# Kernel tuning notes

Measured on AMD Instinct MI355X. Metric: run time of the kernel, lower is better.

The kernel has to match this reference:

```python
"""Hybrid decoder trunk: DEPTH layers with parallel head groups (Hymba-style).

Each layer: RMSNorm -> ONE combined input projection whose columns are split into
  [diff-attention q | k | v | RG-LRU x-branch | RG-LRU gate-branch]
  head group A: causal differential attention (4 heads, partial rotary on first 1/4 of head dims)
  head group B: Griffin recurrent block (width-4 causal depthwise conv -> RG-LRU scan, times GeLU gate)
  group outputs concatenated -> ONE output projection -> residual add.
Then RMSNorm -> squared-ReLU MLP -> residual add, then a Gemma-3n style per-layer
input embedding: sigmoid(gate(RMSNorm(h))) * (p[l] @ W) added to the residual.
Final RMSNorm.

Inputs: x (BATCH, SEQ, D_MODEL) f32, p (DEPTH, BATCH, SEQ, 256) f32,
positions (BATCH, SEQ) int32, stacked per-layer weights with leading DEPTH axis.
Output: (BATCH, SEQ, D_MODEL).
"""
import math
import jax, jax.numpy as jnp
from jax import lax

D_MODEL = 1024
BATCH = 16
SEQ = 2048
DEPTH = 4

ATTN_WIDTH = D_MODEL // 2
RNN_WIDTH = D_MODEL - ATTN_WIDTH
DIFF_HEAD_DIM = 64
N_DIFF_HEADS = ATTN_WIDTH // (2 * DIFF_HEAD_DIM)
V_HEAD_DIM = 2 * DIFF_HEAD_DIM
ROT_DIM = DIFF_HEAD_DIM // 4
ROPE_THETA = 500000.0
LRU_BLOCK = 64
N_LRU_BLOCKS = RNN_WIDTH // LRU_BLOCK
CONV_WIDTH = 4
LRU_C = 8.0
D_FF = 4 * D_MODEL
PLE_DIM = 256
Q_BLOCK = 128
EPS = 1e-6
IN_WIDTH = 3 * ATTN_WIDTH + 2 * RNN_WIDTH


def rms_norm(x, g):
    xf = x.astype(jnp.float32)
    y = xf * lax.rsqrt(jnp.mean(xf * xf, axis=-1, keepdims=True) + EPS)
    return (y * g.astype(jnp.float32)).astype(x.dtype)


def partial_rope(x, positions):
    half = ROT_DIM // 2
    inv_freq = ROPE_THETA ** (-jnp.arange(half, dtype=jnp.float32) * 2.0 / ROT_DIM)
    ang = positions.astype(jnp.float32)[..., None] * inv_freq
    cos = jnp.cos(ang)[:, :, None, None, :]
    sin = jnp.sin(ang)[:, :, None, None, :]
    xr = x[..., :ROT_DIM].astype(jnp.float32)
    x1, x2 = xr[..., :half], xr[..., half:]
    rot = jnp.concatenate([x1 * cos - x2 * sin, x2 * cos + x1 * sin], axis=-1)
    return jnp.concatenate([rot.astype(x.dtype), x[..., ROT_DIM:]], axis=-1)


def diff_attention(q, k, v, lam):
    B, S = q.shape[0], q.shape[1]
    nb = S // Q_BLOCK
    scale = DIFF_HEAD_DIM ** -0.5
    qb = q.reshape(B, nb, Q_BLOCK, N_DIFF_HEADS, 2, DIFF_HEAD_DIM).transpose(1, 0, 2, 3, 4, 5)
    q_idx = jnp.arange(S).reshape(nb, Q_BLOCK)
    k_idx = jnp.arange(S)

    def block(args):
        q_blk, qi = args
        s = jnp.einsum('bqhcd,bkhcd->bhcqk', q_blk, k).astype(jnp.float32) * scale
        mask = qi[:, None] >= k_idx[None, :]
        s = jnp.where(mask, s, -jnp.inf)
        pr = jax.nn.softmax(s, axis=-1)
        attn = pr[:, :, 0] - lam * pr[:, :, 1]
        return jnp.einsum('bhqk,bkhe->bqhe', attn.astype(v.dtype), v)

    out = lax.map(block, (qb, q_idx))
    return out.transpose(1, 0, 2, 3, 4).reshape(B, S, N_DIFF_HEADS, V_HEAD_DIM)


def causal_depthwise_conv(x, w, b):
    y = lax.conv_general_dilated(
        x, w[:, None, :].astype(x.dtype), window_strides=(1,),
        padding=[(CONV_WIDTH - 1, 0)],
        dimension_numbers=('NWC', 'WIO', 'NWC'),
        feature_group_count=x.shape[-1])
    return y + b


def rg_lru(x, w_a, b_a, w_x, b_x, lam_param):
    B, S, _ = x.shape
    xb = x.reshape(B, S, N_LRU_BLOCKS, LRU_BLOCK)
    r = jax.nn.sigmoid((jnp.einsum('bsgi,gij->bsgj', xb, w_a).reshape(B, S, RNN_WIDTH) + b_a).astype(jnp.float32))
    i = jax.nn.sigmoid((jnp.einsum('bsgi,gij->bsgj', xb, w_x).reshape(B, S, RNN_WIDTH) + b_x).astype(jnp.float32))
    log_a = -LRU_C * r * jax.nn.softplus(-lam_param.astype(jnp.float32))
    a = jnp.exp(log_a)
    b = jnp.sqrt(-jnp.expm1(2.0 * log_a)) * (i * x.astype(jnp.float32))

    def combine(left, right):
        a_l, b_l = left
        a_r, b_r = right
        return a_l * a_r, a_r * b_l + b_r

    _, h = lax.associative_scan(combine, (a, b), axis=1)
    return h.astype(x.dtype)


def setup_inputs(seed: int = 0) -> dict:
    key = jax.random.key(seed)
    ks = jax.random.split(key, 24)
    f32 = jnp.float32
    nrm = lambda k, shape, s: jax.random.normal(k, shape, f32) * s
    gain = lambda k, shape: 1.0 + 0.05 * jax.random.normal(k, shape, f32)
    a0 = jax.random.uniform(ks[15], (DEPTH, RNN_WIDTH), f32, 0.9, 0.999)
    s0 = a0 ** (1.0 / LRU_C)
    lru_lambda = jnp.log(s0) - jnp.log1p(-s0)
    positions = jnp.broadcast_to(jnp.arange(SEQ, dtype=jnp.int32)[None, :], (BATCH, SEQ))
    return {
        'x': nrm(ks[0], (BATCH, SEQ, D_MODEL), 1.0),
        'p': nrm(ks[1], (DEPTH, BATCH, SEQ, PLE_DIM), 1.0),
        'positions': positions,
        'w_in': nrm(ks[2], (DEPTH, D_MODEL, IN_WIDTH), D_MODEL ** -0.5),
        'w_out': nrm(ks[3], (DEPTH, D_MODEL, D_MODEL), D_MODEL ** -0.5),
        'g_mix': gain(ks[4], (DEPTH, D_MODEL)),
        'g_subln': gain(ks[5], (DEPTH, V_HEAD_DIM)),
        'lam_q': nrm(ks[6], (DEPTH, 2, DIFF_HEAD_DIM), 0.1),
        'lam_k': nrm(ks[7], (DEPTH, 2, DIFF_HEAD_DIM), 0.1),
        'conv_w': nrm(ks[8], (DEPTH, CONV_WIDTH, RNN_WIDTH), CONV_WIDTH ** -0.5),
        'conv_b': nrm(ks[9], (DEPTH, RNN_WIDTH), 0.01),
        'w_gate_a': nrm(ks[10], (DEPTH, N_LRU_BLOCKS, LRU_BLOCK, LRU_BLOCK), LRU_BLOCK ** -0.5),
        'b_gate_a': nrm(ks[11], (DEPTH, RNN_WIDTH), 0.01),
        'w_gate_x': nrm(ks[12], (DEPTH, N_LRU_BLOCKS, LRU_BLOCK, LRU_BLOCK), LRU_BLOCK ** -0.5),
        'b_gate_x': nrm(ks[13], (DEPTH, RNN_WIDTH), 0.01),
        'lru_lambda': lru_lambda,
        'g_mlp': gain(ks[14], (DEPTH, D_MODEL)),
        'w_mlp_in': nrm(ks[16], (DEPTH, D_MODEL, D_FF), D_MODEL ** -0.5),
        'w_mlp_out': nrm(ks[17], (DEPTH, D_FF, D_MODEL), D_FF ** -0.5),
        'g_ple': gain(ks[18], (DEPTH, D_MODEL)),
        'w_ple_gate': nrm(ks[19], (DEPTH, D_MODEL, D_MODEL), D_MODEL ** -0.5),
        'w_ple_proj': nrm(ks[20], (DEPTH, PLE_DIM, D_MODEL), PLE_DIM ** -0.5),
        'g_final': gain(ks[21], (D_MODEL,)),
    }


def reference(x, p, positions, w_in, w_out, g_mix, g_subln, lam_q, lam_k, conv_w, conv_b,
              w_gate_a, b_gate_a, w_gate_x, b_gate_x, lru_lambda, g_mlp, w_mlp_in, w_mlp_out,
              g_ple, w_ple_gate, w_ple_proj, g_final):
    B, S, _ = x.shape
    h = x
    A, R = ATTN_WIDTH, RNN_WIDTH
    for l in range(DEPTH):
        hn = rms_norm(h, g_mix[l])
        proj = hn @ w_in[l]
        q, k, v, xr, gr = jnp.split(proj, [A, 2 * A, 3 * A, 3 * A + R], axis=-1)
        q = partial_rope(q.reshape(B, S, N_DIFF_HEADS, 2, DIFF_HEAD_DIM), positions)
        k = partial_rope(k.reshape(B, S, N_DIFF_HEADS, 2, DIFF_HEAD_DIM), positions)
        v = v.reshape(B, S, N_DIFF_HEADS, V_HEAD_DIM)
        lam_init = 0.8 - 0.6 * math.exp(-0.3 * l)
        dots = jnp.sum(lam_q[l].astype(jnp.float32) * lam_k[l].astype(jnp.float32), axis=-1)
        lam = jnp.exp(dots[0]) - jnp.exp(dots[1]) + lam_init
        o = diff_attention(q, k, v, lam)
        o = (rms_norm(o, g_subln[l]) * (1.0 - lam_init)).reshape(B, S, A)
        xc = causal_depthwise_conv(xr, conv_w[l], conv_b[l])
        y = rg_lru(xc, w_gate_a[l], b_gate_a[l], w_gate_x[l], b_gate_x[l], lru_lambda[l])
        y = y * jax.nn.gelu(gr)
        h = h + jnp.concatenate([o, y], axis=-1) @ w_out[l]
        hm = rms_norm(h, g_mlp[l])
        h = h + jnp.square(jax.nn.relu(hm @ w_mlp_in[l])) @ w_mlp_out[l]
        gate = jax.nn.sigmoid(rms_norm(h, g_ple[l]) @ w_ple_gate[l])
        h = h + gate * (p[l] @ w_ple_proj[l])
    return rms_norm(h, g_final)
```

## Files before the change

kernel.hip:

```cpp
#include <hip/hip_runtime.h>
#include <cstdio>
#include <cstdint>
__device__ __forceinline__ int tid_opaque() { int t = threadIdx.x; asm volatile("" : "+v"(t)); return t; }
namespace pg8 {
#define PG8_LAS __attribute__((address_space(3)))
typedef unsigned short bf16_t;
typedef short bf16x8 __attribute__((ext_vector_type(8)));
typedef float f32x4 __attribute__((ext_vector_type(4)));
typedef unsigned u32x4 __attribute__((ext_vector_type(4)));
constexpr int BM = 256, BK = 64, HALF = 128, HTB = HALF * BK * 2  , STAGE_BYTES = 8 * HTB, NXCD = 8, WGM = 8;

__host__ __device__ __forceinline__ int lds_byte(int r, int c) { const int st = (r >> 4) * 2 + (c >> 5), rr = r & 15, cc = c & 31, ob = rr * 64 + cc * 2; return st * 1024 + (ob ^ (((ob >> 9) & 1) << 5)); }
__host__ __device__ __forceinline__ void stage_rc(int b, int& R, int& C) { const int st = b / 1024, sb = b % 1024, swz = sb ^ (((sb >> 9) & 1) << 5); R = (st >> 1) * 16 + swz / 64; C = (st & 1) * 32 + (swz % 64) / 2; }
__host__ __device__ __forceinline__ int perm32(int rho) { const int n = rho >> 4, i = rho & 15; return 8 * (i >> 2) + 4 * n + (i & 3); }

struct Unit { int pm, pn; };
struct Gemm { const bf16_t* A; const bf16_t* Bt; int M, N, K; };

struct StaticOrder {
    int nM, nN, nwg, G, c;
    __host__ __device__ void init(int M, int N, int G_, int c_) { nM = M / BM; nN = N / BM; nwg = nM * nN; G = G_; c = c_; }
    __host__ __device__ bool next(int i, Unit& u) const {
        const long L = (long)i * G + c; if (L >= nwg) return false;
        int wgid = (int)L; { const int q = nwg / NXCD, r = nwg % NXCD, xcd = wgid % NXCD, off = wgid / NXCD; wgid = (xcd < r ? xcd * (q + 1) : r * (q + 1) + (xcd - r) * q) + off; }
// ... 48 lines not shown
        float rs[8]; row_rs8(rs, ssq, row0, fq);
        if (rope) {
            int ps[8];
#pragma unroll
            for (int i = 0; i < 8; ++i) ps[i] = pos[row0 + (i >> 2) * HALF + (i & 3) * 16];
            const bool mine = fq < 2; const float sgn = (fq == 0) ? -1.f : 1.f;
            const float invf[8] = {1.0f, 0.1939227432012558f, 0.03760603070259094f, 0.007292664609849453f, 0.0014142135623842478f, 0.00027424818836152554f, 5.3182957344688475e-05f, 1.0313385246263351e-05f};
#pragma unroll
            for (int ai = 0; ai < 2; ++ai)
#pragma unroll
                for (int m = 0; m < 4; ++m) { const int row = row0 + ai * HALF + m * 16; const float r = rs[ai * 4 + m] * sc; const float pf = (float)ps[ai * 4 + m];
                    bf16_t* rowp = O + (size_t)row * ldc + col0;
                    float c[8], sn[8];
#pragma unroll
                    for (int e = 0; e < 8; ++e) { const float rev = __builtin_amdgcn_fractf((pf * invf[e]) * 0.15915494309189535f); c[e] = mine ? __builtin_amdgcn_cosf(rev) : 1.f; sn[e] = mine ? __builtin_amdgcn_sinf(rev) * sgn : 0.f; }
#pragma unroll
                    for (int bj = 0; bj < 2; ++bj) { f32x4 v0 = acc[ai][bj][m][0] * r, v1 = acc[ai][bj][m][1] * r; f32x4 p0, p1;
#pragma unroll
                        for (int e = 0; e < 4; ++e) { p0[e] = __shfl_xor(v0[e], 16); p1[e] = __shfl_xor(v1[e], 16); }
#pragma unroll
                        for (int e = 0; e < 4; ++e) { v0[e] = v0[e] * c[e] + p0[e] * sn[e]; v1[e] = v1[e] * c[4 + e] + p1[e] * sn[4 + e]; }
                        *(u32x4*)(rowp + bj * HALF) = pack8(v0, v1); } }
        } else {
#pragma unroll
            for (int ai = 0; ai < 2; ++ai)
#pragma unroll
                for (int m = 0; m < 4; ++m) { const int row = row0 + ai * HALF + m * 16; const float r = rs[ai * 4 + m] * sc;
                    bf16_t* rowp = O + (size_t)row * ldc + col0;
#pragma unroll
                    for (int bj = 0; bj < 2; ++bj) *(u32x4*)(rowp + bj * HALF) = pack8(acc[ai][bj][m][0] * r, acc[ai][bj][m][1] * r); }
        }
    }
};
struct EpiRes {
    static constexpr bool PERM = true, AFTER_DRAIN = false;
    const float* Hin; float* H; bf16_t* XB; float* ssq;
    __device__ __forceinline__ void operator()(const f32x4 (&acc)[2][2][4][2], const Unit& u, int wr, int wc, int fr, int fq) const {
        const int row0 = u.pm * BM + wr * 64 + fr, col0 = u.pn * BM + wc * 32 + 8 * fq;
#pragma unroll
        for (int ai = 0; ai < 2; ++ai) {
            f32x4 hv[4][2][2];
#pragma unroll
            for (int m = 0; m < 4; ++m)
#pragma unroll
                for (int bj = 0; bj < 2; ++bj) { const float* hp = Hin + (size_t)(row0 + ai * HALF + m * 16) * DMODEL + col0 + bj * HALF; hv[m][bj][0] = *(const f32x4*)hp; hv[m][bj][1] = *(const f32x4*)(hp + 4); }
#pragma unroll
            for (int m = 0; m < 4; ++m) { const int row = row0 + ai * HALF + m * 16; float part = 0.f;
#pragma unroll
                for (int bj = 0; bj < 2; ++bj) { float* hp = H + (size_t)row * DMODEL + col0 + bj * HALF;
                    const f32x4 h0 = hv[m][bj][0] + acc[ai][bj][m][0], h1 = hv[m][bj][1] + acc[ai][bj][m][1];
                    *(f32x4*)hp = h0; *(f32x4*)(hp + 4) = h1; part += sumsq8(h0, h1);
                    *(u32x4*)(XB + (size_t)row * DMODEL + col0 + bj * HALF) = pack8(h0, h1); }
                part += __shfl_xor(part, 16); part += __shfl_xor(part, 32);
                if (fq == 0) ssq[(size_t)row * 16 + u.pn * 4 + wc] = part; }
            asm volatile("" ::: "memory"); }
    }
};
struct EpiMlpIn {
    static constexpr bool PERM = true, AFTER_DRAIN = false;
    bf16_t* O; int ldc; const float* ssq;
    __device__ __forceinline__ void operator()(const f32x4 (&acc)[2][2][4][2], const Unit& u, int wr, int wc, int fr, int fq) const {
        const int row0 = u.pm * BM + wr * 64 + fr, col0 = u.pn * BM + wc * 32 + 8 * fq;
        float rs[8]; row_rs8(rs, ssq, row0, fq);
#pragma unroll
        for (int ai = 0; ai < 2; ++ai)
#pragma unroll
            for (int m = 0; m < 4; ++m) { const int row = row0 + ai * HALF + m * 16; const float r = rs[ai * 4 + m];
                bf16_t* rowp = O + (size_t)row * ldc + col0;
#pragma unroll
                for (int bj = 0; bj < 2; ++bj) { f32x4 v0 = acc[ai][bj][m][0] * r, v1 = acc[ai][bj][m][1] * r;
#pragma unroll
                    for (int e = 0; e < 4; ++e) { const float a = fmaxf(v0[e], 0.f), b = fmaxf(v1[e], 0.f); v0[e] = a * a; v1[e] = b * b; }
                    *(u32x4*)(rowp + bj * HALF) = pack8(v0, v1); } }
    }
};
struct EpiPle {
    static constexpr bool PERM = true, AFTER_DRAIN = false;
    float* H; bf16_t* XBo; const float* ssq_in; float* ssq_out; const bf16_t* PP;
    __device__ __forceinline__ void operator()(const f32x4 (&acc)[2][2][4][2], const Unit& u, int wr, int wc, int fr, int fq) const {
        const int row0 = u.pm * BM + wr * 64 + fr, col0 = u.pn * BM + wc * 32 + 8 * fq;
#pragma unroll
        for (int ai = 0; ai < 2; ++ai) {
          float rs[4];
          { f32x4 p[4];
#pragma unroll
            for (int i = 0; i < 4; ++i) p[i] = *(const f32x4*)(ssq_in + (size_t)(row0 + ai * HALF + i * 16) * 16 + 4 * fq);
#pragma unroll
            for (int i = 0; i < 4; ++i) { float s = (p[i][0] + p[i][1]) + (p[i][2] + p[i][3]); s += __shfl_xor(s, 16); s += __shfl_xor(s, 32); rs[i] = __builtin_amdgcn_rsqf(s * (1.0f / DMODEL) + RMS_EPS); } }
#pragma unroll
          for (int mh = 0; mh < 2; ++mh) {
            f32x4 hv[2][2][2]; u32x4 pw[2][2];
#pragma unroll
            for (int mm = 0; mm < 2; ++mm)
#pragma unroll
                for (int bj = 0; bj < 2; ++bj) { const size_t off = (size_t)(row0 + ai * HALF + (2 * mh + mm) * 16) * DMODEL + col0 + bj * HALF; hv[mm][bj][0] = *(const f32x4*)(H + off); hv[mm][bj][1] = *(const f32x4*)(H + off + 4); pw[mm][bj] = *(const u32x4*)(PP + off); }
#pragma unroll
            for (int mm = 0; mm < 2; ++mm) { const int m = 2 * mh + mm; const int row = row0 + ai * HALF + m * 16; const float r = rs[m]; float part = 0.f;
#pragma unroll
                for (int bj = 0; bj < 2; ++bj) { float* hp = H + (size_t)row * DMODEL + col0 + bj * HALF; const u32x4 w = pw[mm][bj];
                    const f32x4 p0 = {bf_lo(w.x), bf_hi(w.x), bf_lo(w.y), bf_hi(w.y)}, p1 = {bf_lo(w.z), bf_hi(w.z), bf_lo(w.w), bf_hi(w.w)};
                    f32x4 g0 = acc[ai][bj][m][0] * r, g1 = acc[ai][bj][m][1] * r;
#pragma unroll
                    for (int e = 0; e < 4; ++e) { g0[e] = __builtin_amdgcn_rcpf(1.f + __builtin_amdgcn_exp2f(-1.4426950408889634f * g0[e])); g1[e] = __builtin_amdgcn_rcpf(1.f + __builtin_amdgcn_exp2f(-1.4426950408889634f * g1[e])); }
                    const f32x4 h0 = hv[mm][bj][0] + g0 * p0, h1 = hv[mm][bj][1] + g1 * p1;
                    *(f32x4*)hp = h0; *(f32x4*)(hp + 4) = h1; part += sumsq8(h0, h1);
                    *(u32x4*)(XBo + (size_t)row * DMODEL + col0 + bj * HALF) = pack8(h0, h1); }
                part += __shfl_xor(part, 16); part += __shfl_xor(part, 32);
                if (fq == 0) ssq_out[(size_t)row * 16 + u.pn * 4 + wc] = part; }
            asm volatile("" ::: "memory"); } }
    }
};

template <class Epi, class Sched, bool ALIGN_EPI = false, bool SP2 = false>
__device__ __forceinline__ void gemm_phase(PG8_LAS unsigned char* lds, const Gemm g, const Sched& S, const Epi& E) {
    const int tid = tid_opaque(), wid = __builtin_amdgcn_readfirstlane(tid >> 6), lane = tid & 63, wr = wid >> 2, wc = wid & 3, fr = lane & 15, fq = lane >> 4;
    const int K = g.K, nt = K / BK;
    unsigned voffA[2], voffB[2];
#pragma unroll
    for (int i = 0; i < 2; ++i) { int R, C; stage_rc(tid * 16 + i * 8192, R, C); const int Rb = Epi::PERM ? ((R & ~31) + perm32(R & 31)) : R;
        voffA[i] = (unsigned)(R * K + C) * 2u; voffB[i] = (unsigned)(Rb * K + C) * 2u; }
    const size_t kstep = (size_t)(BK * 2);
    const size_t hstep = (size_t)HALF * K * 2;
    const size_t tstep = 2 * hstep;
    const unsigned ldsw = (unsigned)wid * 1024u;
    const int aoff = lds_byte(wr * 64 + fr, fq * 8), boff = lds_byte(wc * 32 + fr, fq * 8);
#define PG8_SA(b, h) (((b) * 2 + (h)) * HTB)
#define PG8_SB(b, h) ((4 + (b) * 2 + (h)) * HTB)
#define PG8_STAGE(bufoff, gbase, voff) do { _Pragma("unroll") for (int _i = 0; _i < 2; ++_i) \
        __builtin_amdgcn_global_load_lds((const unsigned*)((const char*)(gbase) + (voff)[_i]), (PG8_LAS unsigned*)(lds + (bufoff) + ldsw + _i * 8192), 16, 0, 0); } while (0)
#define PG8_LDA(dst, b, h) do { _Pragma("unroll") for (int m = 0; m < 4; ++m) _Pragma("unroll") for (int k = 0; k < 2; ++k) dst[m][k] = *(const PG8_LAS bf16x8*)(lds + PG8_SA(b, h) + aoff + m * 2048 + k * 1024); } while (0)
#define PG8_LDB(dst, b, h) do { _Pragma("unroll") for (int n = 0; n < 2; ++n) _Pragma("unroll") for (int k = 0; k < 2; ++k) dst[n][k] = *(const PG8_LAS bf16x8*)(lds + PG8_SB(b, h) + boff + n * 2048 + k * 1024); } while (0)
#define PG8_MMA(ai, bj, At, Bt) do { __builtin_amdgcn_s_setprio(1); _Pragma("unroll") for (int m = 0; m < 4; ++m) _Pragma("unroll") for (int n = 0; n < 2; ++n) _Pragma("unroll") for (int k = 0; k < 2; ++k) \
        acc[ai][bj][m][n] = __builtin_amdgcn_mfma_f32_16x16x32_bf16(Bt[n][k], At[m][k], acc[ai][bj][m][n], 0, 0, 0); __builtin_amdgcn_s_setprio(0); } while (0)
#define PG8_WAIT_V(n) asm volatile("s_waitcnt vmcnt(" #n ")" ::: "memory")
#define PG8_WAIT_L(n) asm volatile("s_waitcnt lgkmcnt(" #n ")" ::: "memory")
#define PG8_BAR __builtin_amdgcn_s_barrier()
#define PG8_SCHED __builtin_amdgcn_sched_barrier(0)
    Unit cur, nxt; int ui = 0;
    if (!S.next(0, cur)) return;
    f32x4 acc[2][2][4][2];
#pragma unroll
    for (int a = 0; a < 2; ++a)
// ... 298 lines not shown
      for(int d0=0;d0<2;++d0)stg[orow*64+d0*32+r32]=__float2bfloat16(o[d0][r]*rli[r]);}
    asm volatile("s_waitcnt lgkmcnt(0)":::"memory");
    #pragma unroll
    for(int i=0;i<4;++i){const int row=i*8+(lane>>3),ch=lane&7; const u32x4 v=*(const u32x4*)(stg+row*64+ch*8); ATTN_STORE16(Ow+(long)row*PO+ch*8,v);} }
  asm volatile("s_waitcnt lgkmcnt(0)\n\ts_barrier":::"memory");
  #undef DMA_K
  #undef DMA_V
  #undef CMASK
  #undef START
  #undef RESC
  #undef ROT
}
constexpr int ATTN_LDS_BYTES=LDS_BYTES;
#undef SBAR
#undef WAIT_BAR
}
#include <hip/hip_cooperative_groups.h>
namespace cg = cooperative_groups;
constexpr int NWAVES = 8;
constexpr int BATCH = 16, SEQ = 2048, D = 1024, DEPTH = 4, FF = 4096, PLE = 256, INW = 2560, AW = 512, RW = 512;
constexpr int M = BATCH * SEQ;
constexpr size_t MiB = 1u << 20;
constexpr size_t WS_CS = 1 * MiB;
constexpr size_t WS_SSQ0 = 3 * MiB, WS_SSQ1 = 5 * MiB;
constexpr size_t WS_W = 8 * MiB, W_LAYER = 25 * MiB + 512 * 1024;
constexpr size_t WO_IN = 0, WO_OUT = 5 * MiB, WO_W1 = 7 * MiB, WO_W2 = 15 * MiB, WO_PG = 23 * MiB, WO_PP = 25 * MiB;
constexpr size_t WS_P16 = 110 * MiB;
constexpr size_t WS_XB0 = 126 * MiB;
constexpr size_t WS_R = 190 * MiB;
constexpr size_t WS_PROJ = WS_R;
constexpr size_t WS_OV = WS_R + 160 * MiB;
constexpr size_t WS_AO = WS_R + 224 * MiB;
constexpr size_t WS_HB = WS_R;
constexpr size_t WS_PP = WS_R;
constexpr size_t WS_END = WS_R + 288 * MiB;
static_assert(WS_W + DEPTH * W_LAYER <= WS_P16 && WS_P16 + (size_t)M * PLE * 2 <= WS_XB0 && WS_XB0 + (size_t)M * D * 2 <= WS_R && WS_HB + (size_t)M * FF * 2 <= WS_END, "d_ws map");
constexpr int RING_BYTES = 131072;
constexpr int LDS_BYTES = 147456;

#define GAS __attribute__((address_space(1)))
#define LAS __attribute__((address_space(3)))
typedef unsigned short bf16;
typedef unsigned v4u __attribute__((ext_vector_type(4)));
typedef float f32x4 __attribute__((ext_vector_type(4)));
typedef short bf16x8 __attribute__((ext_vector_type(8)));
#define LDS_WAIT() asm volatile("s_waitcnt lgkmcnt(0)" ::: "memory")
#define VM_WAIT() asm volatile("s_waitcnt vmcnt(0)" ::: "memory")
__device__ __forceinline__ unsigned f2bf(float f) { unsigned u = __builtin_bit_cast(unsigned, f); return (u + 0x7fffu + ((u >> 16) & 1u)) >> 16; }
__device__ __forceinline__ unsigned pk2(float lo, float hi) { unsigned r; asm("v_cvt_pk_bf16_f32 %0, %1, %2" : "=v"(r) : "v"(lo), "v"(hi)); return r; }
__device__ __forceinline__ float bf2f(unsigned short v) { return __uint_as_float((unsigned)v << 16); }
__device__ __forceinline__ float sigmoid_f(float x) { return __builtin_amdgcn_rcpf(1.f + __builtin_amdgcn_exp2f(-1.4426950408889634f * x)); }

typedef GAS unsigned gu32;
#define RLX_AGENT __ATOMIC_RELAXED, __HIP_MEMORY_SCOPE_AGENT
#define XB_TMO      128
#define XB_XCNT(j)  (256  + 64 * (j))
#define XB_XSUB(j)  (1280 + 64 * (j))
#define XB_XGEN(j)  (2304 + 64 * (j))
#define XB_TOP      3328
#define XB_TOPGEN   3392
#define XCD_BAR_WORDS 3456
#define XB_SPIN_CAP (1u << 18)

__device__ __forceinline__ unsigned xb_ld(unsigned* p)              { return __hip_atomic_load(p, __ATOMIC_RELAXED, __HIP_MEMORY_SCOPE_AGENT); }
__device__ __forceinline__ unsigned xb_add(unsigned* p, unsigned v) { return __hip_atomic_fetch_add(p, v, __ATOMIC_RELAXED, __HIP_MEMORY_SCOPE_AGENT); }
__device__ __forceinline__ unsigned xb_xcc_id() { return (unsigned)__builtin_amdgcn_s_getreg((3 << 11) | 20) & 0xFu; }
// ... 79 lines not shown
    const int nblk = N / 32, kb = item / nblk, nb = item % nblk, k0 = 64 * kb, n0 = 32 * nb;
    const int c = lane & 7;
    float v[32];
#pragma unroll
    for (int i = 0; i < 32; ++i) v[i] = W[(size_t)(k0 + 2 * i + (lane >> 5)) * N + n0 + (lane & 31)];
    f32x4 ga = {1.f, 1.f, 1.f, 1.f}, gb = ga;
    if (gain) { ga = *(const f32x4*)(gain + k0 + 8 * c); gb = *(const f32x4*)(gain + k0 + 8 * c + 4); }
#pragma unroll
    for (int i = 0; i < 32; ++i) scr[(2 * i + (lane >> 5)) * 33 + (lane & 31)] = v[i];
    LDS_WAIT(); asm volatile("" ::: "memory");
#pragma unroll
    for (int j = 0; j < 4; ++j) { const int n = (lane >> 3) + 8 * j; const LAS float* s = scr + (8 * c) * 33 + n;
        v4u o; o.x = pk2(s[0 * 33] * ga.x, s[1 * 33] * ga.y); o.y = pk2(s[2 * 33] * ga.z, s[3 * 33] * ga.w); o.z = pk2(s[4 * 33] * gb.x, s[5 * 33] * gb.y); o.w = pk2(s[6 * 33] * gb.z, s[7 * 33] * gb.w);
        *(GAS v4u*)(WT + (size_t)(n0 + n) * K + k0 + 8 * c) = o; }
    LDS_WAIT(); asm volatile("" ::: "memory");
}
__device__ __forceinline__ void p0_prologue(Frame& F) {
    const Who W = who();
    LAS float* scr = (LAS float*)(F.lds + W.wave * 16384);
    const int gw = W.vcu * NWAVES + W.wave, NGW = W.G * NWAVES;
    unsigned char* ws = FWS(0);
    const float *w_in = FIN(I_WIN), *w_out = FIN(I_WOUT), *w_mlp_in = FIN(I_WMLPIN), *w_mlp_out = FIN(I_WMLPOUT), *w_ple_gate = FIN(I_WPLEGATE), *w_ple_proj = FIN(I_WPLEPROJ), *g_mix = FIN(I_GMIX), *g_mlp = FIN(I_GMLP), *g_ple = FIN(I_GPLE);
    constexpr int I_IN = (D / 64) * (INW / 32), I_OUT = (D / 64) * (D / 32), I_1 = (D / 64) * (FF / 32), I_2 = (FF / 64) * (D / 32), I_PG = I_OUT, I_PP = (PLE / 64) * (D / 32);
    constexpr int PER_L = I_IN + I_OUT + I_1 + I_2 + I_PG + I_PP;
    for (int it = gw; it < DEPTH * PER_L; it += NGW) {
        const int l = it / PER_L; int r = it % PER_L; bf16* wl = (bf16*)(ws + WS_W + (size_t)l * W_LAYER);
        if (r < I_IN) { p0_transpose_item(w_in + (size_t)l * D * INW, g_mix + l * D, D, INW, (bf16*)((unsigned char*)wl + WO_IN), scr, r, W.lane); continue; } r -= I_IN;
        if (r < I_OUT) { p0_transpose_item(w_out + (size_t)l * D * D, nullptr, D, D, (bf16*)((unsigned char*)wl + WO_OUT), scr, r, W.lane); continue; } r -= I_OUT;
        if (r < I_1) { p0_transpose_item(w_mlp_in + (size_t)l * D * FF, g_mlp + l * D, D, FF, (bf16*)((unsigned char*)wl + WO_W1), scr, r, W.lane); continue; } r -= I_1;
        if (r < I_2) { p0_transpose_item(w_mlp_out + (size_t)l * FF * D, nullptr, FF, D, (bf16*)((unsigned char*)wl + WO_W2), scr, r, W.lane); continue; } r -= I_2;
        if (r < I_PG) { p0_transpose_item(w_ple_gate + (size_t)l * D * D, g_ple + l * D, D, D, (bf16*)((unsigned char*)wl + WO_PG), scr, r, W.lane); continue; } r -= I_PG;
        p0_transpose_item(w_ple_proj + (size_t)l * PLE * D, nullptr, PLE, D, (bf16*)((unsigned char*)wl + WO_PP), scr, r, W.lane);
    }
    const float* x_ = FIN(I_X); float* H_ = FOUT(); bf16* XB1_ = (bf16*)(ws + WS_OV); float* SSQ1_ = (float*)(ws + WS_SSQ1); float* CS_ = (float*)(ws + WS_CS); const int* pos_ = (const int*)FIN(I_POS);
#pragma unroll 4
    for (int m = gw; m < M; m += NGW) {
        const GAS f32x4* xr = (const GAS f32x4*)(x_ + (size_t)m * D) + W.lane;
        GAS unsigned long long* o8 = (GAS unsigned long long*)(XB1_ + (size_t)m * D) + W.lane; float s = 0.f;
#pragma unroll
        for (int j = 0; j < 4; ++j) { const f32x4 v = xr[64 * j]; s += (v.x * v.x + v.y * v.y) + (v.z * v.z + v.w * v.w);
            o8[64 * j] = (unsigned long long)pk2(v.x, v.y) | ((unsigned long long)pk2(v.z, v.w) << 32); }
        s = wave_sum(s);
        if (W.lane < 16) SSQ1_[(size_t)m * 16 + W.lane] = (W.lane == 0) ? s : 0.f;
    }
}
__device__ __forceinline__ void convert_p(Frame& F, int l) {
    const Who W = who();
    const float* src = FIN(I_P) + (size_t)l * M * PLE; bf16* P16_ = (bf16*)FWS(WS_P16);
#pragma unroll 4
    for (size_t e = (size_t)W.vcu * NWAVES * 64 + W.tid; e < (size_t)M * PLE / 8; e += (size_t)W.G * NWAVES * 64) {
        const f32x4 a = *(const GAS f32x4*)(src + e * 8), b = *(const GAS f32x4*)(src + e * 8 + 4);
        v4u o; o.x = pk2(a.x, a.y); o.y = pk2(a.z, a.w); o.z = pk2(b.x, b.y); o.w = pk2(b.z, b.w);
        *(GAS v4u*)(P16_ + e * 8) = o; }
}
__device__ __forceinline__ void final_norm(Frame& F) {
    const Who W = who();
    const int gw = W.vcu * NWAVES + W.wave, NGW = W.G * NWAVES;
    const float* SSQ1_ = (const float*)FWS(WS_SSQ1); float* H_ = FOUT(); const float* gf_ = FIN(I_GFINAL);
#pragma unroll 4
    for (int m = gw; m < M; m += NGW) {
        const float rs = pg8::row_rs(SSQ1_, m);
        GAS f32x4* hr = (GAS f32x4*)(H_ + (size_t)m * D) + W.lane; const GAS f32x4* gr = (const GAS f32x4*)gf_ + W.lane;
#pragma unroll
        for (int j = 0; j < 4; ++j) { const f32x4 v = hr[64 * j], g = gr[64 * j]; hr[64 * j] = v * rs * g; }
    }
}

__device__ __forceinline__ void lru_item(Frame& F, int l, int item) {
    const int b = item >> 4, g = (item >> 1) & 7, hf = item & 1;
    const int tid_ = tid_opaque(), lane = tid_ & 63, w = __builtin_amdgcn_readfirstlane(tid_ >> 6), r = lane & 15, q = lane >> 4;
    LAS float* xcs = (LAS float*)(F.lds + w * 4352);
    LAS float* car = (LAS float*)(F.lds + 36864);
    const bf16* pj = (const bf16*)FWS(WS_PROJ) + (size_t)b * SEQ * INW;
    bf16* ao = (bf16*)FWS(WS_AO) + (size_t)b * SEQ * D;
    v4u* lb = (v4u*)FWS(WS_XB0) + ((size_t)item * NWAVES + w) * (16 * 2 * 64) + lane;
    const int t0 = w * 256;
    const bf16* gcol = pj + 3 * AW + RW + g * 64 + hf * 32 + r;
    bf16* ycol = ao + AW + g * 64 + hf * 32 + r;
    float hin[2] = {0.f, 0.f};
    {
        const int cch = g * 64 + lane;
        const float* conv_w = FIN(I_CONVW);
        const float cw0 = conv_w[(l * 4 + 0) * RW + cch], cw1 = conv_w[(l * 4 + 1) * RW + cch], cw2 = conv_w[(l * 4 + 2) * RW + cch], cw3 = conv_w[(l * 4 + 3) * RW + cch], cb = FIN(I_CONVB)[l * RW + cch];
        bf16x8 Bf[2][2][2];
#pragma unroll
        for (int gate = 0; gate < 2; ++gate) { const float* W = (gate ? FIN(I_WGX) : FIN(I_WGA)) + (size_t)(l * 8 + g) * 64 * 64;
#pragma unroll
            for (int n = 0; n < 2; ++n)
#pragma unroll
                for (int kk = 0; kk < 2; ++kk) { const float* wp = W + (size_t)(32 * kk + 8 * q) * 64 + hf * 32 + 16 * n + r; v4u pw;
                    pw.x = pk2(wp[0 * 64], wp[1 * 64]); pw.y = pk2(wp[2 * 64], wp[3 * 64]); pw.z = pk2(wp[4 * 64], wp[5 * 64]); pw.w = pk2(wp[6 * 64], wp[7 * 64]);
                    Bf[gate][n][kk] = __builtin_bit_cast(bf16x8, pw); } }
        float ba[2], bx[2], sp8[2];
#pragma unroll
        for (int n = 0; n < 2; ++n) { const int ch = l * RW + g * 64 + hf * 32 + 16 * n + r; ba[n] = FIN(I_BGA)[ch]; bx[n] = FIN(I_BGX)[ch];
            const float z = -FIN(I_LRULAM)[ch]; sp8[n] = 8.f * (fmaxf(z, 0.f) + log1pf(__expf(-fabsf(z)))); }
        const bf16* xcol = pj + 3 * AW + cch;
// ... 106 lines not shown
        *(GAS v4u*)(AO_ + row * D + h * 128 + e8) = o; }
}

struct Args { const void* in[23]; float* out; unsigned char* ws; int ph_lo, ph_hi; };
constexpr int N_PHASES = 2 + 6 * DEPTH;
__global__ void __launch_bounds__(NWAVES * 64, 2) hymba_fwd(Args args) {
    extern __shared__ __attribute__((aligned(16))) unsigned char lds[];
    cg::grid_group grid = cg::this_grid();
    Frame F;
    F.lds = (LAS unsigned char*)lds;
    { LAS unsigned long long* tabw = (LAS unsigned long long*)(F.lds + RING_BYTES + 1024);
      if (threadIdx.x == 0) {
#pragma unroll
          for (int k = 0; k < 23; ++k) tabw[k] = (unsigned long long)args.in[k];
          tabw[23] = (unsigned long long)args.out; tabw[24] = (unsigned long long)args.ws; }
      F.tab = tabw; }
    __syncthreads();
    const int lo = args.ph_lo, hi = args.ph_hi;
#define IN(k) (lo <= (k) && (k) < hi)
#define SEAM(k) do { if (IN(k) && IN((k) + 1)) xcd_barrier(bar); } while (0)

    if (blockIdx.x == 0) { unsigned* bw = (unsigned*)args.ws; for (int u = threadIdx.x; u < XCD_BAR_WORDS; u += NWAVES * 64) bw[u] = 0u; }
    if (threadIdx.x < 2) ((volatile LAS unsigned*)(F.lds + RING_BYTES + 2048))[threadIdx.x] = 0u;
    if (IN(0)) { p0_prologue(F); }
    grid.sync();
    XcdBarrier bar = xcd_barrier_post((unsigned*)args.ws, (volatile LAS unsigned*)(F.lds + RING_BYTES + 2048));

#pragma unroll 1
    for (int l_ = 0; l_ < DEPTH; ++l_) {
        const int pb = 1 + 6 * l_;
        if (IN(pb + 0)) {
            const Who W = who(); const int l = opaque_s(l_);
            unsigned char* ws = FWS(0); const unsigned char* wl = ws + WS_W + (size_t)l * W_LAYER;
            pg8::Gemm g{(const bf16*)(ws + WS_OV), (const bf16*)(wl + WO_IN), M, INW, D}; pg8::StaticOrder S; S.init(M, INW, W.G, opaque_s((int)blockIdx.x));
            pg8::EpiIn E{(bf16*)(ws + WS_PROJ), INW, (const float*)(ws + WS_SSQ1), (const int*)FIN(I_POS), attn_body::C2};
            pg8::gemm_phase<pg8::EpiIn, pg8::StaticOrder, true, true>(F.lds, g, S, E);
        }
        SEAM(pb + 0);
        if (IN(pb + 1)) {
            const Who W = who(); const int l = opaque_s(l_);
            float lam, oscale;
            { const float* lq = FIN(I_LAMQ) + l * 128; const float* lk = FIN(I_LAMK) + l * 128;
              const float d0 = wave_sum(lq[W.lane] * lk[W.lane]), d1 = wave_sum(lq[64 + W.lane] * lk[64 + W.lane]);
              const float li = 0.8f - 0.6f * __expf(-0.3f * (float)l); lam = __expf(d0) - __expf(d1) + li; oscale = 1.f - li; }
#if defined(PROBE_ATTN2)
            for (int rep_ = 0; rep_ < 2; ++rep_)
#endif
            for (int item = W.vcu; item < 256; item += W.G) {
                const int bh = item >> 2, s = item & 3, b = bh >> 2, h = bh & 3;
                const attn_body::bf16* pj = (const attn_body::bf16*)((const bf16*)FWS(WS_PROJ) + (size_t)b * SEQ * INW); attn_body::bf16* ov = (attn_body::bf16*)((bf16*)FWS(WS_OV) + (size_t)b * SEQ * D);
#pragma unroll 1
                for (int k = 0; k < 2; ++k) { const int qb = k ? 7 - s : s;
#pragma unroll 1
                    for (int j = 0; j < 4; ++j) { const int c = j >> 1, vh = j & 1;
                        attn_body::attn_unit<8>(qb, pj + (h * 2 + c) * 64, pj + AW + (h * 2 + c) * 64, pj + 2 * AW + h * 128 + vh * 64, ov + h * 256 + c * 128 + vh * 64, (char*)lds); }
                    VM_WAIT(); __syncthreads(); __builtin_amdgcn_fence(__ATOMIC_ACQUIRE, "agent"); VM_WAIT();
                    attn_post(F, l, b, h, qb, lam, oscale);
                }
            }
            __syncthreads();
#if defined(PROBE_LRU2)
            for (int rep_ = 0; rep_ < 2; ++rep_)
#endif
            for (int item = W.vcu; item < 256; item += W.G) lru_item(F, l, item);
        }
        SEAM(pb + 1);
        if (IN(pb + 2)) {
            const Who W = who(); const int l = opaque_s(l_);
            unsigned char* ws = FWS(0); const unsigned char* wl = ws + WS_W + (size_t)l * W_LAYER;
            pg8::Gemm g{(const bf16*)(ws + WS_AO), (const bf16*)(wl + WO_OUT), M, D, D}; pg8::StaticOrder S; S.init(M, D, W.G, opaque_s((int)blockIdx.x));
            float* Hp = FOUT(); pg8::EpiRes E{l == 0 ? FIN(I_X) : (const float*)Hp, Hp, (bf16*)(ws + WS_XB0), (float*)(ws + WS_SSQ0)};
            pg8::gemm_phase<pg8::EpiRes, pg8::StaticOrder, true, true>(F.lds, g, S, E);
        }
        SEAM(pb + 2);
        if (IN(pb + 3)) {
            const Who W = who(); const int l = opaque_s(l_);
            convert_p(F, l);
            unsigned char* ws = FWS(0); const unsigned char* wl = ws + WS_W + (size_t)l * W_LAYER;
            pg8::Gemm g{(const bf16*)(ws + WS_XB0), (const bf16*)(wl + WO_W1), M, FF, D}; pg8::StaticOrder S; S.init(M, FF, W.G, opaque_s((int)blockIdx.x));
            pg8::EpiMlpIn E{(bf16*)(ws + WS_HB), FF, (const float*)(ws + WS_SSQ0)};
            pg8::gemm_phase<pg8::EpiMlpIn, pg8::StaticOrder, true, true>(F.lds, g, S, E);
        }
        SEAM(pb + 3);
        if (IN(pb + 4)) {
            const Who W = who(); const int l = opaque_s(l_);
            unsigned char* ws = FWS(0); const unsigned char* wl = ws + WS_W + (size_t)l * W_LAYER;
            pg8::Gemm g{(const bf16*)(ws + WS_HB), (const bf16*)(wl + WO_W2), M, D, FF}; pg8::StaticOrder S; S.init(M, D, W.G, opaque_s((int)blockIdx.x));
            float* Hp = FOUT(); pg8::EpiRes E{Hp, Hp, (bf16*)(ws + WS_XB0), (float*)(ws + WS_SSQ0)};
            pg8::gemm_phase<pg8::EpiRes, pg8::StaticOrder, true, true>(F.lds, g, S, E);
        }
        SEAM(pb + 4);
        if (IN(pb + 5)) {
            const Who W = who(); const int l = opaque_s(l_);
            { unsigned char* ws = FWS(0); const unsigned char* wl = ws + WS_W + (size_t)l * W_LAYER;
              pg8::Gemm g{(const bf16*)(ws + WS_P16), (const bf16*)(wl + WO_PP), M, D, opaque_s(PLE)}; pg8::StaticOrder S; S.init(M, D, W.G, opaque_s((int)blockIdx.x));
              pg8::EpiPlain E{(bf16*)(ws + WS_PP), D};
              pg8::gemm_phase<pg8::EpiPlain, pg8::StaticOrder, true, true>(F.lds, g, S, E); }
            VM_WAIT(); __syncthreads();
            { unsigned char* ws = FWS(0); const unsigned char* wl = ws + WS_W + (size_t)l * W_LAYER;
              pg8::Gemm g{(const bf16*)(ws + WS_XB0), (const bf16*)(wl + WO_PG), M, D, D}; pg8::StaticOrder S; S.init(M, D, W.G, opaque_s((int)blockIdx.x));
              pg8::EpiPle E{FOUT(), (bf16*)(ws + WS_OV), (const float*)(ws + WS_SSQ0), (float*)(ws + WS_SSQ1), (const bf16*)(ws + WS_PP)};
              pg8::gemm_phase<pg8::EpiPle, pg8::StaticOrder, true, true>(F.lds, g, S, E); }
        }
        SEAM(pb + 5);
    }
    if (IN(N_PHASES - 1)) final_norm(F);
#undef IN
#undef SEAM
}

extern "C" void kernel_launch(void* const* d_in, const int* in_sizes, int n_in, void* d_out, int out_size, void* d_ws, size_t ws_size, hipStream_t stream) {
    static int grid = 0;
    if (grid == 0) {
        if (n_in != 23 || in_sizes[0] != M * D || out_size != M * D || ws_size < WS_END) { fprintf(stderr, "kernel_launch: unexpected shapes: n_in %d in0 %d out %d ws %zu (need %zu); nothing launched\n", n_in, n_in > 0 ? in_sizes[0] : -1, out_size, ws_size, (size_t)WS_END); grid = -1; return; }
        int dev = 0, cus = 0, per_cu = 0;
        if (hipGetDevice(&dev) != hipSuccess || hipDeviceGetAttribute(&cus, hipDeviceAttributeMultiprocessorCount, dev) != hipSuccess) { grid = -1; return; }
        if (hipFuncSetAttribute((const void*)hymba_fwd, hipFuncAttributeMaxDynamicSharedMemorySize, LDS_BYTES) != hipSuccess) { fprintf(stderr, "kernel_launch: hipFuncSetAttribute failed\n"); grid = -1; return; }
        if (hipOccupancyMaxActiveBlocksPerMultiprocessor(&per_cu, (const void*)hymba_fwd, NWAVES * 64, LDS_BYTES) != hipSuccess || per_cu < 1) { fprintf(stderr, "kernel_launch: occupancy query reports %d\n", per_cu); per_cu = 1; }
        (void)hipGetLastError();
        grid = cus * per_cu;
    }
    if (grid < 0) return;
    Args a{};
    for (int i = 0; i < 23; ++i) a.in[i] = d_in[i];
    a.out = (float*)d_out; a.ws = (unsigned char*)d_ws;
#ifndef MK_CUTS
    a.ph_lo = 0; a.ph_hi = N_PHASES;
    void* kargs[] = {&a};
    hipError_t e = hipLaunchCooperativeKernel((const void*)hymba_fwd, dim3(grid), dim3(NWAVES * 64), kargs, LDS_BYTES, stream);
    if (e != hipSuccess) fprintf(stderr, "kernel_launch: cooperative launch failed: %s (grid %d)\n", hipGetErrorString(e), grid);
#else
    for (int ph = 0; ph < N_PHASES; ++ph) { a.ph_lo = ph; a.ph_hi = ph + 1; void* kargs[] = {&a};
        hipError_t e = hipLaunchCooperativeKernel((const void*)hymba_fwd, dim3(grid), dim3(NWAVES * 64), kargs, LDS_BYTES, stream);
        if (e != hipSuccess) { fprintf(stderr, "kernel_launch: launch %d failed: %s\n", ph, hipGetErrorString(e)); break; } }
// ... 3 lines not shown
```

Baseline: 5.859 ms.

## Keep residual stream in bf16 instead of f32 to cut epilogue traffic

The fp32 residual H is dropped. The residual now lives only as bf16 in the output buffer and workspace, and the residual, MLP and PLE epilogues read it back from those bf16 copies instead of loading and storing f32. This removes an f32 read and write per element in each residual-add epilogue and reuses the output buffer as a bf16 scratch area. In exchange the residual is rounded to bf16 after every add, which accumulates precision loss across layers and may move results away from the f32 reference.

```diff
diff --git a/kernel.hip b/kernel.hip
--- a/kernel.hip
+++ b/kernel.hip
@@ -104,28 +104,27 @@
         }
     }
 };
+__device__ __forceinline__ void unpack8(const u32x4 w, f32x4& a, f32x4& b) { a = (f32x4){bf_lo(w.x), bf_hi(w.x), bf_lo(w.y), bf_hi(w.y)}; b = (f32x4){bf_lo(w.z), bf_hi(w.z), bf_lo(w.w), bf_hi(w.w)}; }
 struct EpiRes {
     static constexpr bool PERM = true, AFTER_DRAIN = false;
-    const float* Hin; float* H; bf16_t* XB; float* ssq;
+    const bf16_t* Rin; bf16_t* XBo; float* ssq;
     __device__ __forceinline__ void operator()(const f32x4 (&acc)[2][2][4][2], const Unit& u, int wr, int wc, int fr, int fq) const {
         const int row0 = u.pm * BM + wr * 64 + fr, col0 = u.pn * BM + wc * 32 + 8 * fq;
-#pragma unroll
-        for (int ai = 0; ai < 2; ++ai) {
-            f32x4 hv[4][2][2];
-#pragma unroll
-            for (int m = 0; m < 4; ++m)
-#pragma unroll
-                for (int bj = 0; bj < 2; ++bj) { const float* hp = Hin + (size_t)(row0 + ai * HALF + m * 16) * DMODEL + col0 + bj * HALF; hv[m][bj][0] = *(const f32x4*)hp; hv[m][bj][1] = *(const f32x4*)(hp + 4); }
+        u32x4 rv[8][2];
+#pragma unroll
+        for (int i = 0; i < 8; ++i)
+#pragma unroll
+            for (int bj = 0; bj < 2; ++bj) rv[i][bj] = *(const u32x4*)(Rin + (size_t)(row0 + (i >> 2) * HALF + (i & 3) * 16) * DMODEL + col0 + bj * HALF);
+#pragma unroll
+        for (int ai = 0; ai < 2; ++ai)
 #pragma unroll
             for (int m = 0; m < 4; ++m) { const int row = row0 + ai * HALF + m * 16; float part = 0.f;
 #pragma unroll
-                for (int bj = 0; bj < 2; ++bj) { float* hp = H + (size_t)row * DMODEL + col0 + bj * HALF;
-                    const f32x4 h0 = hv[m][bj][0] + acc[ai][bj][m][0], h1 = hv[m][bj][1] + acc[ai][bj][m][1];
-                    *(f32x4*)hp = h0; *(f32x4*)(hp + 4) = h1; part += sumsq8(h0, h1);
-                    *(u32x4*)(XB + (size_t)row * DMODEL + col0 + bj * HALF) = pack8(h0, h1); }
+                for (int bj = 0; bj < 2; ++bj) { f32x4 r0, r1; unpack8(rv[ai * 4 + m][bj], r0, r1);
+                    const f32x4 h0 = r0 + acc[ai][bj][m][0], h1 = r1 + acc[ai][bj][m][1]; part += sumsq8(h0, h1);
+                    *(u32x4*)(XBo + (size_t)row * DMODEL + col0 + bj * HALF) = pack8(h0, h1); }
                 part += __shfl_xor(part, 16); part += __shfl_xor(part, 32);
                 if (fq == 0) ssq[(size_t)row * 16 + u.pn * 4 + wc] = part; }
-            asm volatile("" ::: "memory"); }
     }
 };
 struct EpiMlpIn {
@@ -148,38 +147,31 @@
 };
 struct EpiPle {
     static constexpr bool PERM = true, AFTER_DRAIN = false;
-    float* H; bf16_t* XBo; const float* ssq_in; float* ssq_out; const bf16_t* PP;
+    const bf16_t* Rin; bf16_t* XBo; const float* ssq_in; float* ssq_out; const bf16_t* PP;
     __device__ __forceinline__ void operator()(const f32x4 (&acc)[2][2][4][2], const Unit& u, int wr, int wc, int fr, int fq) const {
         const int row0 = u.pm * BM + wr * 64 + fr, col0 = u.pn * BM + wc * 32 + 8 * fq;
 #pragma unroll
-        for (int ai = 0; ai < 2; ++ai) {
-          float rs[4];
-          { f32x4 p[4];
-#pragma unroll
-            for (int i = 0; i < 4; ++i) p[i] = *(const f32x4*)(ssq_in + (size_t)(row0 + ai * HALF + i * 16) * 16 + 4 * fq);
-#pragma unroll
-            for (int i = 0; i < 4; ++i) { float s = (p[i][0] + p[i][1]) + (p[i][2] + p[i][3]); s += __shfl_xor(s, 16); s += __shfl_xor(s, 32); rs[i] = __builtin_amdgcn_rsqf(s * (1.0f / DMODEL) + RMS_EPS); } }
+        for (int ai = 0; ai < 2; ++ai)
 #pragma unroll
           for (int mh = 0; mh < 2; ++mh) {
-            f32x4 hv[2][2][2]; u32x4 pw[2][2];
-#pragma unroll
-            for (int mm = 0; mm < 2; ++mm)
-#pragma unroll
-                for (int bj = 0; bj < 2; ++bj) { const size_t off = (size_t)(row0 + ai * HALF + (2 * mh + mm) * 16) * DMODEL + col0 + bj * HALF; hv[mm][bj][0] = *(const f32x4*)(H + off); hv[mm][bj][1] = *(const f32x4*)(H + off + 4); pw[mm][bj] = *(const u32x4*)(PP + off); }
-#pragma unroll
-            for (int mm = 0; mm < 2; ++mm) { const int m = 2 * mh + mm; const int row = row0 + ai * HALF + m * 16; const float r = rs[m]; float part = 0.f;
-#pragma unroll
-                for (int bj = 0; bj < 2; ++bj) { float* hp = H + (size_t)row * DMODEL + col0 + bj * HALF; const u32x4 w = pw[mm][bj];
-                    const f32x4 p0 = {bf_lo(w.x), bf_hi(w.x), bf_lo(w.y), bf_hi(w.y)}, p1 = {bf_lo(w.z), bf_hi(w.z), bf_lo(w.w), bf_hi(w.w)};
+            u32x4 rv[2][2], pw[2][2]; f32x4 p[2];
+#pragma unroll
+            for (int mm = 0; mm < 2; ++mm) { const int rowl = row0 + ai * HALF + (2 * mh + mm) * 16; p[mm] = *(const f32x4*)(ssq_in + (size_t)rowl * 16 + 4 * fq);
+#pragma unroll
+                for (int bj = 0; bj < 2; ++bj) { const size_t off = (size_t)rowl * DMODEL + col0 + bj * HALF; rv[mm][bj] = *(const u32x4*)(Rin + off); pw[mm][bj] = *(const u32x4*)(PP + off); } }
+#pragma unroll
+            for (int mm = 0; mm < 2; ++mm) { const int m = 2 * mh + mm; const int row = row0 + ai * HALF + m * 16; float part = 0.f;
+                float sr = (p[mm][0] + p[mm][1]) + (p[mm][2] + p[mm][3]); sr += __shfl_xor(sr, 16); sr += __shfl_xor(sr, 32); const float r = __builtin_amdgcn_rsqf(sr * (1.0f / DMODEL) + RMS_EPS);
+#pragma unroll
+                for (int bj = 0; bj < 2; ++bj) { f32x4 r0, r1, p0, p1; unpack8(rv[mm][bj], r0, r1); unpack8(pw[mm][bj], p0, p1);
                     f32x4 g0 = acc[ai][bj][m][0] * r, g1 = acc[ai][bj][m][1] * r;
 #pragma unroll
                     for (int e = 0; e < 4; ++e) { g0[e] = __builtin_amdgcn_rcpf(1.f + __builtin_amdgcn_exp2f(-1.4426950408889634f * g0[e])); g1[e] = __builtin_amdgcn_rcpf(1.f + __builtin_amdgcn_exp2f(-1.4426950408889634f * g1[e])); }
-                    const f32x4 h0 = hv[mm][bj][0] + g0 * p0, h1 = hv[mm][bj][1] + g1 * p1;
-                    *(f32x4*)hp = h0; *(f32x4*)(hp + 4) = h1; part += sumsq8(h0, h1);
+                    const f32x4 h0 = r0 + g0 * p0, h1 = r1 + g1 * p1; part += sumsq8(h0, h1);
                     *(u32x4*)(XBo + (size_t)row * DMODEL + col0 + bj * HALF) = pack8(h0, h1); }
                 part += __shfl_xor(part, 16); part += __shfl_xor(part, 32);
                 if (fq == 0) ssq_out[(size_t)row * 16 + u.pn * 4 + wc] = part; }
-            asm volatile("" ::: "memory"); } }
+            asm volatile("" ::: "memory"); }
     }
 };
 
@@ -544,6 +536,7 @@
 constexpr size_t WS_OV = WS_R + 160 * MiB;
 constexpr size_t WS_AO = WS_R + 224 * MiB;
 constexpr size_t WS_HB = WS_R;
+constexpr size_t WS_XBF = WS_R + 64 * MiB;
 constexpr size_t WS_PP = WS_R;
 constexpr size_t WS_END = WS_R + 288 * MiB;
 static_assert(WS_W + DEPTH * W_LAYER <= WS_P16 && WS_P16 + (size_t)M * PLE * 2 <= WS_XB0 && WS_XB0 + (size_t)M * D * 2 <= WS_R && WS_HB + (size_t)M * FF * 2 <= WS_END, "d_ws map");
@@ -689,7 +682,7 @@
         if (r < I_PG) { p0_transpose_item(w_ple_gate + (size_t)l * D * D, g_ple + l * D, D, D, (bf16*)((unsigned char*)wl + WO_PG), scr, r, W.lane); continue; } r -= I_PG;
         p0_transpose_item(w_ple_proj + (size_t)l * PLE * D, nullptr, PLE, D, (bf16*)((unsigned char*)wl + WO_PP), scr, r, W.lane);
     }
-    const float* x_ = FIN(I_X); float* H_ = FOUT(); bf16* XB1_ = (bf16*)(ws + WS_OV); float* SSQ1_ = (float*)(ws + WS_SSQ1); float* CS_ = (float*)(ws + WS_CS); const int* pos_ = (const int*)FIN(I_POS);
+    const float* x_ = FIN(I_X); bf16* XB1_ = (bf16*)FOUT(); float* SSQ1_ = (float*)(ws + WS_SSQ1); float* CS_ = (float*)(ws + WS_CS); const int* pos_ = (const int*)FIN(I_POS);
 #pragma unroll 4
     for (int m = gw; m < M; m += NGW) {
         const GAS f32x4* xr = (const GAS f32x4*)(x_ + (size_t)m * D) + W.lane;
@@ -713,13 +706,14 @@
 __device__ __forceinline__ void final_norm(Frame& F) {
     const Who W = who();
     const int gw = W.vcu * NWAVES + W.wave, NGW = W.G * NWAVES;
-    const float* SSQ1_ = (const float*)FWS(WS_SSQ1); float* H_ = FOUT(); const float* gf_ = FIN(I_GFINAL);
+    const float* SSQ1_ = (const float*)FWS(WS_SSQ1); float* O_ = FOUT(); const float* gf_ = FIN(I_GFINAL); const bf16* XBF_ = (const bf16*)FWS(WS_XBF);
 #pragma unroll 4
     for (int m = gw; m < M; m += NGW) {
         const float rs = pg8::row_rs(SSQ1_, m);
-        GAS f32x4* hr = (GAS f32x4*)(H_ + (size_t)m * D) + W.lane; const GAS f32x4* gr = (const GAS f32x4*)gf_ + W.lane;
-#pragma unroll
-        for (int j = 0; j < 4; ++j) { const f32x4 v = hr[64 * j], g = gr[64 * j]; hr[64 * j] = v * rs * g; }
+        const GAS unsigned long long* hr = (const GAS unsigned long long*)(XBF_ + (size_t)m * D) + W.lane; GAS f32x4* orow = (GAS f32x4*)(O_ + (size_t)m * D) + W.lane; const GAS f32x4* gr = (const GAS f32x4*)gf_ + W.lane;
+#pragma unroll
+        for (int j = 0; j < 4; ++j) { const unsigned long long w8 = hr[64 * j]; const unsigned lo = (unsigned)w8, hi = (unsigned)(w8 >> 32); const f32x4 g = gr[64 * j];
+            const f32x4 v = {pg8::bf_lo(lo), pg8::bf_hi(lo), pg8::bf_lo(hi), pg8::bf_hi(hi)}; orow[64 * j] = v * rs * g; }
     }
 }
 
@@ -892,7 +886,7 @@
         if (IN(pb + 0)) {
             const Who W = who(); const int l = opaque_s(l_);
             unsigned char* ws = FWS(0); const unsigned char* wl = ws + WS_W + (size_t)l * W_LAYER;
-            pg8::Gemm g{(const bf16*)(ws + WS_OV), (const bf16*)(wl + WO_IN), M, INW, D}; pg8::StaticOrder S; S.init(M, INW, W.G, opaque_s((int)blockIdx.x));
+            pg8::Gemm g{(const bf16*)FOUT(), (const bf16*)(wl + WO_IN), M, INW, D}; pg8::StaticOrder S; S.init(M, INW, W.G, opaque_s((int)blockIdx.x));
             pg8::EpiIn E{(bf16*)(ws + WS_PROJ), INW, (const float*)(ws + WS_SSQ1), (const int*)FIN(I_POS), attn_body::C2};
             pg8::gemm_phase<pg8::EpiIn, pg8::StaticOrder, true, true>(F.lds, g, S, E);
         }
@@ -929,7 +923,7 @@
             const Who W = who(); const int l = opaque_s(l_);
             unsigned char* ws = FWS(0); const unsigned char* wl = ws + WS_W + (size_t)l * W_LAYER;
             pg8::Gemm g{(const bf16*)(ws + WS_AO), (const bf16*)(wl + WO_OUT), M, D, D}; pg8::StaticOrder S; S.init(M, D, W.G, opaque_s((int)blockIdx.x));
-            float* Hp = FOUT(); pg8::EpiRes E{l == 0 ? FIN(I_X) : (const float*)Hp, Hp, (bf16*)(ws + WS_XB0), (float*)(ws + WS_SSQ0)};
+            pg8::EpiRes E{(const bf16*)FOUT(), (bf16*)(ws + WS_XB0), (float*)(ws + WS_SSQ0)};
             pg8::gemm_phase<pg8::EpiRes, pg8::StaticOrder, true, true>(F.lds, g, S, E);
         }
         SEAM(pb + 2);
@@ -946,7 +940,7 @@
             const Who W = who(); const int l = opaque_s(l_);
             unsigned char* ws = FWS(0); const unsigned char* wl = ws + WS_W + (size_t)l * W_LAYER;
             pg8::Gemm g{(const bf16*)(ws + WS_HB), (const bf16*)(wl + WO_W2), M, D, FF}; pg8::StaticOrder S; S.init(M, D, W.G, opaque_s((int)blockIdx.x));
-            float* Hp = FOUT(); pg8::EpiRes E{Hp, Hp, (bf16*)(ws + WS_XB0), (float*)(ws + WS_SSQ0)};
+            pg8::EpiRes E{(const bf16*)(ws + WS_XB0), (bf16*)(ws + WS_XB0), (float*)(ws + WS_SSQ0)};
             pg8::gemm_phase<pg8::EpiRes, pg8::StaticOrder, true, true>(F.lds, g, S, E);
         }
         SEAM(pb + 4);
@@ -959,7 +953,7 @@
             VM_WAIT(); __syncthreads();
             { unsigned char* ws = FWS(0); const unsigned char* wl = ws + WS_W + (size_t)l * W_LAYER;
               pg8::Gemm g{(const bf16*)(ws + WS_XB0), (const bf16*)(wl + WO_PG), M, D, D}; pg8::StaticOrder S; S.init(M, D, W.G, opaque_s((int)blockIdx.x));
-              pg8::EpiPle E{FOUT(), (bf16*)(ws + WS_OV), (const float*)(ws + WS_SSQ0), (float*)(ws + WS_SSQ1), (const bf16*)(ws + WS_PP)};
+              pg8::EpiPle E{(const bf16*)(ws + WS_XB0), (l == DEPTH - 1) ? (bf16*)(ws + WS_XBF) : (bf16*)FOUT(), (const float*)(ws + WS_SSQ0), (float*)(ws + WS_SSQ1), (const bf16*)(ws + WS_PP)};
               pg8::gemm_phase<pg8::EpiPle, pg8::StaticOrder, true, true>(F.lds, g, S, E); }
         }
         SEAM(pb + 5);
```

New measurement: 5.327 ms. -9.1%, faster.
